# Performance work log

Hardware: AMD Instinct MI355X
Metric: run time of the kernel (lower is better)

The kernel has to match this reference:

```python
"""Hybrid interleaved decoder trunk: DEPTH residual layers alternating between
(A) a short gated depthwise-convolution mixer (LFM2 style) and
(B) forgetting attention (FoX style, data-dependent cumulative log-forget bias,
    QK-norm, no other positional encoding).
Each layer is one pre-RMSNorm mixer sub-layer whose single combined input
projection also yields a SiLU output-gate path (Mamba-block widening), followed by
one output projection added to the residual stream.

Inputs:
  x               (BATCH, SEQ, D_MODEL) float32
  conv_norm_g     (N_CONV, D_MODEL)
  conv_w_in       (N_CONV, D_MODEL, 4*D_MODEL)   columns = [B | C | x | gate]
  conv_w          (N_CONV, CONV_WIDTH, D_MODEL)  depthwise causal conv taps
  conv_w_out      (N_CONV, D_MODEL, D_MODEL)
  attn_norm_g     (N_ATTN, D_MODEL)
  attn_w_in       (N_ATTN, D_MODEL, 4*D_MODEL + N_HEADS) columns = [q | k | v | gate | forget]
  attn_b_f        (N_ATTN, N_HEADS)
  attn_q_norm_g   (N_ATTN, HEAD_DIM)
  attn_k_norm_g   (N_ATTN, HEAD_DIM)
  attn_w_out      (N_ATTN, D_MODEL, D_MODEL)
Output: (BATCH, SEQ, D_MODEL)
"""
import math
import jax, jax.numpy as jnp
from jax import lax

D_MODEL = 1024
BATCH = 1
SEQ = 16384
DEPTH = 2

N_MIXERS = 2
N_CONV = (DEPTH + 1) // 2
N_ATTN = DEPTH // 2
CONV_WIDTH = 3
HEAD_DIM = 64
N_HEADS = D_MODEL // HEAD_DIM
Q_BLOCK = 128
RMS_EPS = 1e-6


def _rmsnorm(x, g):
    xf = x.astype(jnp.float32)
    inv = lax.rsqrt(jnp.mean(xf * xf, axis=-1, keepdims=True) + RMS_EPS)
    return (xf * inv * g.astype(jnp.float32)).astype(x.dtype)


def _short_conv_layer(x, norm_g, w_in, conv_w, w_out):
    h = _rmsnorm(x, norm_g)
    proj = jnp.einsum('bsd,de->bse', h, w_in)
    b_g, c_g, xin, z = jnp.split(proj, 4, axis=-1)
    u = c_g * xin
    y = lax.conv_general_dilated(
        u, conv_w[:, None, :].astype(u.dtype),
        window_strides=(1,), padding=[(CONV_WIDTH - 1, 0)],
        dimension_numbers=('NWC', 'WIO', 'NWC'),
        feature_group_count=D_MODEL)
    y = b_g * y * jax.nn.silu(z)
    return x + jnp.einsum('bse,ed->bsd', y, w_out)


def _forgetting_attention(q, k, v, log_f):
    S = q.shape[2]
    c = jnp.cumsum(log_f, axis=-1)
    scale = 1.0 / math.sqrt(HEAD_DIM)
    kpos = jnp.arange(S)
    neg = jnp.finfo(jnp.float32).min

    def block(i):
        start = i * Q_BLOCK
        qb = lax.dynamic_slice_in_dim(q, start, Q_BLOCK, axis=2)
        cb = lax.dynamic_slice_in_dim(c, start, Q_BLOCK, axis=2)
        s = jnp.einsum('bhqd,bhkd->bhqk', qb, k) * scale
        s = s + cb[..., :, None] - c[..., None, :]
        qpos = start + jnp.arange(Q_BLOCK)
        s = jnp.where(kpos[None, :] <= qpos[:, None], s, neg)
        p = jax.nn.softmax(s, axis=-1)
        return jnp.einsum('bhqk,bhkd->bhqd', p, v)

    out = lax.map(block, jnp.arange(S // Q_BLOCK))
    nb, b, h, qn, dh = out.shape
    return jnp.transpose(out, (1, 2, 0, 3, 4)).reshape(b, h, nb * qn, dh)


def _attn_layer(x, norm_g, w_in, b_f, q_g, k_g, w_out):
    B, S, D = x.shape
    h = _rmsnorm(x, norm_g)
    proj = jnp.einsum('bsd,de->bse', h, w_in)
    q = proj[..., 0 * D:1 * D]
    k = proj[..., 1 * D:2 * D]
    v = proj[..., 2 * D:3 * D]
    z = proj[..., 3 * D:4 * D]
    f_logit = proj[..., 4 * D:].astype(jnp.float32) + b_f.astype(jnp.float32)
    to_heads = lambda t: jnp.transpose(t.reshape(B, S, N_HEADS, HEAD_DIM), (0, 2, 1, 3))
    q = _rmsnorm(to_heads(q), q_g).astype(jnp.float32)
    k = _rmsnorm(to_heads(k), k_g).astype(jnp.float32)
    v = to_heads(v).astype(jnp.float32)
    log_f = jnp.transpose(jax.nn.log_sigmoid(f_logit), (0, 2, 1))
    o = _forgetting_attention(q, k, v, log_f)
    o = jnp.transpose(o, (0, 2, 1, 3)).reshape(B, S, D).astype(x.dtype)
    o = o * jax.nn.silu(z)
    return x + jnp.einsum('bse,ed->bsd', o, w_out)


def setup_inputs(seed: int = 0) -> dict:
    key = jax.random.key(seed)
    ks = jax.random.split(key, 12)
    D = D_MODEL
    s_d = D ** -0.5
    x = jax.random.normal(ks[0], (BATCH, SEQ, D), jnp.float32)
    conv_norm_g = 1.0 + 0.02 * jax.random.normal(ks[1], (N_CONV, D), jnp.float32)
    conv_w_in = jax.random.normal(ks[2], (N_CONV, D, 4 * D), jnp.float32) * s_d
    conv_w = jax.random.normal(ks[3], (N_CONV, CONV_WIDTH, D), jnp.float32) * (CONV_WIDTH ** -0.5)
    conv_w_out = jax.random.normal(ks[4], (N_CONV, D, D), jnp.float32) * s_d
    attn_norm_g = 1.0 + 0.02 * jax.random.normal(ks[5], (N_ATTN, D), jnp.float32)
    attn_w_in = jax.random.normal(ks[6], (N_ATTN, D, 4 * D + N_HEADS), jnp.float32) * s_d
    attn_b_f = jax.random.uniform(ks[7], (N_ATTN, N_HEADS), jnp.float32, 1.0, 4.0)
    attn_q_norm_g = 1.0 + 0.02 * jax.random.normal(ks[8], (N_ATTN, HEAD_DIM), jnp.float32)
    attn_k_norm_g = 1.0 + 0.02 * jax.random.normal(ks[9], (N_ATTN, HEAD_DIM), jnp.float32)
    attn_w_out = jax.random.normal(ks[10], (N_ATTN, D, D), jnp.float32) * s_d
    return {"x": x, "conv_norm_g": conv_norm_g, "conv_w_in": conv_w_in, "conv_w": conv_w,
            "conv_w_out": conv_w_out, "attn_norm_g": attn_norm_g, "attn_w_in": attn_w_in,
            "attn_b_f": attn_b_f, "attn_q_norm_g": attn_q_norm_g, "attn_k_norm_g": attn_k_norm_g,
            "attn_w_out": attn_w_out}


def reference(x, conv_norm_g, conv_w_in, conv_w, conv_w_out, attn_norm_g, attn_w_in,
              attn_b_f, attn_q_norm_g, attn_k_norm_g, attn_w_out):
    for i in range(DEPTH):
        j = i // N_MIXERS
        if i % N_MIXERS == 0:
            x = _short_conv_layer(x, conv_norm_g[j], conv_w_in[j], conv_w[j], conv_w_out[j])
        else:
            x = _attn_layer(x, attn_norm_g[j], attn_w_in[j], attn_b_f[j],
                            attn_q_norm_g[j], attn_k_norm_g[j], attn_w_out[j])
    return x
```

## Files before the change

kernel.hip:

```cpp
#include <hip/hip_runtime.h>
#include <hip/hip_cooperative_groups.h>
#include <cstdio>
#include <cstdint>
namespace cg = cooperative_groups;
namespace pg8 {
#define PG8_LAS __attribute__((address_space(3)))
typedef unsigned short bf16_t;
typedef short bf16x8 __attribute__((ext_vector_type(8)));
typedef float f32x4 __attribute__((ext_vector_type(4)));
typedef unsigned u32x4 __attribute__((ext_vector_type(4)));
constexpr int BM = 256, BK = 64, HALF = 128, HTB = HALF * BK * 2  , STAGE_BYTES = 8 * HTB, NXCD = 8, WGM = 8;

__host__ __device__ __forceinline__ int lds_byte(int r, int c) { const int st = (r >> 4) * 2 + (c >> 5), rr = r & 15, cc = c & 31, ob = rr * 64 + cc * 2; return st * 1024 + (ob ^ (((ob >> 9) & 1) << 5)); }
__host__ __device__ __forceinline__ void stage_rc(int b, int& R, int& C) { const int st = b / 1024, sb = b % 1024, swz = sb ^ (((sb >> 9) & 1) << 5); R = (st >> 1) * 16 + swz / 64; C = (st & 1) * 32 + (swz % 64) / 2; }
__host__ __device__ __forceinline__ int perm32(int rho) { const int n = rho >> 4, i = rho & 15; return 8 * (i >> 2) + 4 * n + (i & 3); }

struct Unit { int pm, pn; };
struct Gemm { const bf16_t* A; const bf16_t* Bt; int M, N, K; };

struct StaticOrder {
    int nM, nN, nwg, G, c;
    __host__ __device__ void init(int M, int N, int G_, int c_) { nM = M / BM; nN = N / BM; nwg = nM * nN; G = G_; c = c_; }
    __host__ __device__ bool next(int i, Unit& u) const {
        const long L = (long)i * G + c; if (L >= nwg) return false;
// ... 39 lines not shown
                up = uu;
                if (b == 0 && m == 0 && fr < 2) { *(f32x4*)(HU + ((size_t)u.pm * 2 + fr) * 1024 + d0) = uu; *(f32x4*)(HG + ((size_t)u.pm * 2 + fr) * 1024 + d0) = g; }
                else { u32x2 wy; wy.x = cvt_pk_bf16(y[0], y[1]); wy.y = cvt_pk_bf16(y[2], y[3]); *(u32x2*)(Y + (size_t)row * 1024 + d0) = wy; } } }
    }
};
struct EpiConvOut {
    static constexpr bool PERM = true, AFTER_DRAIN = false;
    const bf16_t* XN; const float* RMS0; const float* G0; bf16_t* X1B; float* SSQ;
    __device__ __forceinline__ void operator()(const f32x4 (&acc)[2][2][4][2], const Unit& u, int wr, int wc, int fr, int fq) const {
        const int row0 = u.pm * BM + wr * 64 + fr, col0 = u.pn * BM + wc * 32 + 8 * fq;
        f32x4 gi[2][2];
#pragma unroll
        for (int bj = 0; bj < 2; ++bj)
#pragma unroll
            for (int n = 0; n < 2; ++n) { const f32x4 gg = *(const f32x4*)(G0 + col0 + bj * HALF + n * 4); gi[bj][n] = (f32x4){1.0f / gg[0], 1.0f / gg[1], 1.0f / gg[2], 1.0f / gg[3]}; }
#pragma unroll
        for (int ai = 0; ai < 2; ++ai)
#pragma unroll
            for (int m = 0; m < 4; ++m) { const int row = row0 + ai * HALF + m * 16; float s = 0.f; const float rms = RMS0[row];
#pragma unroll
                for (int bj = 0; bj < 2; ++bj) { const size_t off = (size_t)row * 1024 + col0 + bj * HALF;
                    const u32x4 xw = *(const u32x4*)(XN + off);
                    const f32x4 x0 = {__uint_as_float(xw.x << 16), __uint_as_float(xw.x & 0xffff0000u), __uint_as_float(xw.y << 16), __uint_as_float(xw.y & 0xffff0000u)};
                    const f32x4 x1 = {__uint_as_float(xw.z << 16), __uint_as_float(xw.z & 0xffff0000u), __uint_as_float(xw.w << 16), __uint_as_float(xw.w & 0xffff0000u)};
                    const f32x4 v0 = x0 * gi[bj][0] * rms + acc[ai][bj][m][0], v1 = x1 * gi[bj][1] * rms + acc[ai][bj][m][1];
                    s += ((v0[0] * v0[0] + v0[1] * v0[1]) + (v0[2] * v0[2] + v0[3] * v0[3])) + ((v1[0] * v1[0] + v1[1] * v1[1]) + (v1[2] * v1[2] + v1[3] * v1[3]));
                    u32x4 w; w.x = cvt_pk_bf16(v0[0], v0[1]); w.y = cvt_pk_bf16(v0[2], v0[3]); w.z = cvt_pk_bf16(v1[0], v1[1]); w.w = cvt_pk_bf16(v1[2], v1[3]); *(u32x4*)(X1B + off) = w; }
                s += __shfl_xor(s, 16); s += __shfl_xor(s, 32);
                if (fq == 0) SSQ[(size_t)row * 16 + u.pn * 4 + wc] = s; }
    }
};
struct EpiAttnIn {
    static constexpr bool PERM = true, AFTER_DRAIN = false;
    bf16_t* Q; bf16_t* K; bf16_t* V; bf16_t* SZ; const float* SSQ; const float* gq; const float* gk; float qscale;
    __device__ __forceinline__ void operator()(const f32x4 (&acc)[2][2][4][2], const Unit& u, int wr, int wc, int fr, int fq) const {
        const int kind = u.pn >> 2, hb = (u.pn & 3) * 4 + wc, row0 = u.pm * BM + wr * 64 + fr, col0 = hb * 64 + 8 * fq;
        bf16_t* base = kind == 0 ? Q : kind == 1 ? K : kind == 2 ? V : SZ;
        const float* g = kind == 0 ? gq : gk; const float post = kind == 0 ? qscale : 1.0f;
        f32x4 gv[2][2];
#pragma unroll
        for (int bj = 0; bj < 2; ++bj)
#pragma unroll
            for (int n = 0; n < 2; ++n) gv[bj][n] = *(const f32x4*)(g + 32 * bj + 8 * fq + 4 * n);
        float rsv[2][4];
#pragma unroll
        for (int ai = 0; ai < 2; ++ai)
#pragma unroll
            for (int m = 0; m < 4; ++m) { const f32x4 sa = *((const f32x4*)(SSQ + (size_t)(row0 + ai * HALF + m * 16) * 16) + fq); rsv[ai][m] = (sa[0] + sa[1]) + (sa[2] + sa[3]); }
#pragma unroll
        for (int ai = 0; ai < 2; ++ai)
#pragma unroll
            for (int m = 0; m < 4; ++m) { float ss = rsv[ai][m]; ss += __shfl_xor(ss, 16); ss += __shfl_xor(ss, 32); rsv[ai][m] = __builtin_amdgcn_rsqf(ss * (1.0f / 1024.0f) + 1e-6f); }
#pragma unroll
        for (int ai = 0; ai < 2; ++ai)
#pragma unroll
            for (int m = 0; m < 4; ++m) { const int row = row0 + ai * HALF + m * 16;
                const float rs = rsv[ai][m];
                f32x4 v[2][2];
#pragma unroll
                for (int bj = 0; bj < 2; ++bj)
#pragma unroll
                    for (int n = 0; n < 2; ++n) v[bj][n] = acc[ai][bj][m][n] * rs;
                if (kind < 2) { float hs = 0.f;
#pragma unroll
                    for (int bj = 0; bj < 2; ++bj)
#pragma unroll
                        for (int n = 0; n < 2; ++n) { const f32x4 x = v[bj][n]; hs += (x[0] * x[0] + x[1] * x[1]) + (x[2] * x[2] + x[3] * x[3]); }
                    hs += __shfl_xor(hs, 16); hs += __shfl_xor(hs, 32);
                    const float r = __builtin_amdgcn_rsqf(hs * (1.0f / 64.0f) + 1e-6f) * post;
#pragma unroll
                    for (int bj = 0; bj < 2; ++bj)
#pragma unroll
                        for (int n = 0; n < 2; ++n) v[bj][n] = v[bj][n] * r * gv[bj][n];
                } else if (kind == 3) {
#pragma unroll
                    for (int bj = 0; bj < 2; ++bj)
#pragma unroll
                        for (int n = 0; n < 2; ++n)
#pragma unroll
                            for (int e = 0; e < 4; ++e) v[bj][n][e] = v[bj][n][e] * sigmoid_f(v[bj][n][e]);
                }
#pragma unroll
                for (int bj = 0; bj < 2; ++bj) { u32x4 w; w.x = cvt_pk_bf16(v[bj][0][0], v[bj][0][1]); w.y = cvt_pk_bf16(v[bj][0][2], v[bj][0][3]); w.z = cvt_pk_bf16(v[bj][1][0], v[bj][1][1]); w.w = cvt_pk_bf16(v[bj][1][2], v[bj][1][3]);
                    const size_t off = (kind == 1 || kind == 2) ? ((size_t)hb * 16384 + row) * 64 + 8 * fq + 32 * bj
                                                                 : (size_t)row * 1024 + col0 + 32 * bj;
                    *(u32x4*)(base + off) = w; } }
    }
};
struct EpiOut {
    static constexpr bool PERM = true, AFTER_DRAIN = false;
    const bf16_t* X1B; float* OUT;
    __device__ __forceinline__ void operator()(const f32x4 (&acc)[2][2][4][2], const Unit& u, int wr, int wc, int fr, int fq) const {
        const int row0 = u.pm * BM + wr * 64 + fr, col0 = u.pn * BM + wc * 32 + 8 * fq;
#pragma unroll
        for (int ai = 0; ai < 2; ++ai)
#pragma unroll
            for (int m = 0; m < 4; ++m)
#pragma unroll
                for (int bj = 0; bj < 2; ++bj) { const size_t off = (size_t)(row0 + ai * HALF + m * 16) * 1024 + col0 + bj * HALF; const u32x4 w = *(const u32x4*)(X1B + off);
                    const f32x4 b0 = {__uint_as_float(w.x << 16), __uint_as_float(w.x & 0xffff0000u), __uint_as_float(w.y << 16), __uint_as_float(w.y & 0xffff0000u)};
                    const f32x4 b1 = {__uint_as_float(w.z << 16), __uint_as_float(w.z & 0xffff0000u), __uint_as_float(w.w << 16), __uint_as_float(w.w & 0xffff0000u)};
                    __builtin_nontemporal_store(b0 + acc[ai][bj][m][0], (f32x4*)(OUT + off)); __builtin_nontemporal_store(b1 + acc[ai][bj][m][1], (f32x4*)(OUT + off + 4)); }
    }
};

template <class Epi, class Sched, bool ALIGN_EPI = false, bool SP2 = false>
__device__ __forceinline__ void gemm_phase(PG8_LAS unsigned char* lds, const Gemm g, const Sched& S, const Epi& E) {
    int tid_ = threadIdx.x; asm volatile("" : "+v"(tid_));
    const int tid = tid_, wid = __builtin_amdgcn_readfirstlane(tid >> 6), lane = tid & 63, wr = wid >> 2, wc = wid & 3, fr = lane & 15, fq = lane >> 4;
    const int K = g.K, nt = K / BK;
    unsigned voffA[2], voffB[2];
#pragma unroll
    for (int i = 0; i < 2; ++i) { int R, C; stage_rc(tid * 16 + i * 8192, R, C); const int Rb = Epi::PERM ? ((R & ~31) + perm32(R & 31)) : R;
        voffA[i] = (unsigned)(R * K + C) * 2u; voffB[i] = (unsigned)(Rb * K + C) * 2u; }
    const size_t kstep = (size_t)(BK * 2);
    const size_t hstep = (size_t)HALF * K * 2;
    const size_t tstep = 2 * hstep;
    const unsigned ldsw = (unsigned)wid * 1024u;
    const int aoff = lds_byte(wr * 64 + fr, fq * 8), boff = lds_byte(wc * 32 + fr, fq * 8);
#define PG8_SA(b, h) (((b) * 2 + (h)) * HTB)
#define PG8_SB(b, h) ((4 + (b) * 2 + (h)) * HTB)
#define PG8_STAGE(bufoff, gbase, voff) do { _Pragma("unroll") for (int _i = 0; _i < 2; ++_i) \
        __builtin_amdgcn_global_load_lds((const unsigned*)((const char*)(gbase) + (voff)[_i]), (PG8_LAS unsigned*)(lds + (bufoff) + ldsw + _i * 8192), 16, 0, 0); } while (0)
#define PG8_LDA(dst, b, h) do { _Pragma("unroll") for (int m = 0; m < 4; ++m) _Pragma("unroll") for (int k = 0; k < 2; ++k) dst[m][k] = *(const PG8_LAS bf16x8*)(lds + PG8_SA(b, h) + aoff + m * 2048 + k * 1024); } while (0)
#define PG8_LDB(dst, b, h) do { _Pragma("unroll") for (int n = 0; n < 2; ++n) _Pragma("unroll") for (int k = 0; k < 2; ++k) dst[n][k] = *(const PG8_LAS bf16x8*)(lds + PG8_SB(b, h) + boff + n * 2048 + k * 1024); } while (0)
#define PG8_MMA(ai, bj, At, Bt) do { __builtin_amdgcn_s_setprio(1); _Pragma("unroll") for (int m = 0; m < 4; ++m) _Pragma("unroll") for (int n = 0; n < 2; ++n) _Pragma("unroll") for (int k = 0; k < 2; ++k) \
        acc[ai][bj][m][n] = __builtin_amdgcn_mfma_f32_16x16x32_bf16(Bt[n][k], At[m][k], acc[ai][bj][m][n], 0, 0, 0); __builtin_amdgcn_s_setprio(0); } while (0)
#define PG8_WAIT_V(n) asm volatile("s_waitcnt vmcnt(" #n ")" ::: "memory")
#define PG8_WAIT_L(n) asm volatile("s_waitcnt lgkmcnt(" #n ")" ::: "memory")
#define PG8_BAR __builtin_amdgcn_s_barrier()
#define PG8_SCHED __builtin_amdgcn_sched_barrier(0)
    Unit cur, nxt; int ui = 0;
    if (!S.next(0, cur)) return;
    f32x4 acc[2][2][4][2];
#pragma unroll
    for (int a = 0; a < 2; ++a)
#pragma unroll
        for (int b = 0; b < 2; ++b)
#pragma unroll
            for (int m = 0; m < 4; ++m)
#pragma unroll
                for (int n = 0; n < 2; ++n) acc[a][b][m][n] = (f32x4){0.f, 0.f, 0.f, 0.f};
    bf16x8 At[4][2], B0[2][2], B1[2][2];
    const char* cA = (const char*)g.A + (size_t)cur.pm * tstep; const char* cB = (const char*)g.Bt + (size_t)cur.pn * tstep;
    S.a_ready(cur);
    if constexpr (SP2) {
        PG8_STAGE(PG8_SB(0, 0), cB, voffB); PG8_STAGE(PG8_SB(0, 1), cB + hstep, voffB); PG8_STAGE(PG8_SA(0, 0), cA, voffA); PG8_STAGE(PG8_SA(0, 1), cA + hstep, voffA);
        if (wr == 1) PG8_BAR;
        PG8_WAIT_V(2); PG8_BAR;
        PG8_STAGE(PG8_SB(1, 0), cB + kstep, voffB); PG8_STAGE(PG8_SA(1, 0), cA + kstep, voffA); PG8_STAGE(PG8_SB(1, 1), cB + hstep + kstep, voffB);
        PG8_WAIT_V(6); PG8_BAR;
    } else {
        PG8_STAGE(PG8_SB(0, 0), cB, voffB); PG8_STAGE(PG8_SA(0, 0), cA, voffA); PG8_STAGE(PG8_SB(0, 1), cB + hstep, voffB); PG8_STAGE(PG8_SA(0, 1), cA + hstep, voffA);
        if (wr == 1) PG8_BAR;
        PG8_WAIT_V(4); PG8_BAR;
        PG8_STAGE(PG8_SB(1, 0), cB + kstep, voffB); PG8_STAGE(PG8_SA(1, 0), cA + kstep, voffA); PG8_STAGE(PG8_SB(1, 1), cB + hstep + kstep, voffB);
        PG8_WAIT_V(6); PG8_BAR;
    }
    for (;;) {
        const bool has_next = S.next(ui + 1, nxt);
        const char* nA = has_next ? (const char*)g.A + (size_t)nxt.pm * tstep : cA; const char* nB = has_next ? (const char*)g.Bt + (size_t)nxt.pn * tstep : cB;
        for (int t = 0; t < nt; t += 2) {
            const bool last = (t == nt - 2);
            const char* a1 = cA + (size_t)(t + 1) * kstep;
            const char* a2 = last ? nA : cA + (size_t)(t + 2) * kstep; const char* b2 = last ? nB : cB + (size_t)(t + 2) * kstep;
            const char* a3 = a2 + kstep; const char* b3 = b2 + kstep;
            if (last && has_next) S.a_ready(nxt);
            if constexpr (SP2) {
            PG8_LDB(B0, 0, 0); PG8_LDB(B1, 0, 1); PG8_SCHED; PG8_LDA(At, 0, 0); PG8_STAGE(PG8_SA(1, 1), a1 + hstep, voffA);
// ... 89 lines not shown
__device__ __forceinline__ void qkt(f32x16&p0,f32x16&p1,const char*Kslot,const bf16x8*qr,const f32x16&negm,int r32,int hi){
  const char*kb=Kslot+hi*1024+r32*16;
  #pragma unroll
  for(int d0=0;d0<4;++d0){
    const bf16x8 b0=*reinterpret_cast<const bf16x8*>(kb+d0*2048);
    const bf16x8 b1=*reinterpret_cast<const bf16x8*>(kb+d0*2048+512);
    if(d0==0){p0=__builtin_amdgcn_mfma_f32_32x32x16_bf16(b0,qr[0],negm,0,0,0);p1=__builtin_amdgcn_mfma_f32_32x32x16_bf16(b1,qr[0],negm,0,0,0);}
    else{p0=__builtin_amdgcn_mfma_f32_32x32x16_bf16(b0,qr[d0],p0,0,0,0);p1=__builtin_amdgcn_mfma_f32_32x32x16_bf16(b1,qr[d0],p1,0,0,0);}}
}
typedef short v4i16_t __attribute__((ext_vector_type(4)));
__device__ __forceinline__ void kload8(bf16x8*kf,lds_cptr kp){
  kf[0]=*(const __attribute__((address_space(3))) bf16x8*)(kp);      kf[1]=*(const __attribute__((address_space(3))) bf16x8*)(kp+512);
  kf[2]=*(const __attribute__((address_space(3))) bf16x8*)(kp+2048); kf[3]=*(const __attribute__((address_space(3))) bf16x8*)(kp+2560);
  kf[4]=*(const __attribute__((address_space(3))) bf16x8*)(kp+4096); kf[5]=*(const __attribute__((address_space(3))) bf16x8*)(kp+4608);
  kf[6]=*(const __attribute__((address_space(3))) bf16x8*)(kp+6144); kf[7]=*(const __attribute__((address_space(3))) bf16x8*)(kp+6656);
}
__device__ __forceinline__ void kload2(bf16x8*kf,lds_cptr kp,int j){ kf[2*j]=*(const __attribute__((address_space(3))) bf16x8*)(kp+j*2048); kf[2*j+1]=*(const __attribute__((address_space(3))) bf16x8*)(kp+j*2048+512); }
__device__ __forceinline__ s16x4 vtr(lds_cptr p){ return __builtin_bit_cast(s16x4,__builtin_amdgcn_ds_read_tr16_b64_v4i16((__attribute__((address_space(3))) v4i16_t*)p)); }
__device__ __forceinline__ float rowmax(const f32x16&p0,const f32x16&p1){
  float a=max3f(p0[0],p0[1],p1[0]),b=max3f(p0[2],p0[3],p1[1]);a=max3f(a,p1[2],p1[3]);
  #pragma unroll
  for(int r=4;r<16;r+=4){a=max3f(a,p0[r],p0[r+1]);b=max3f(b,p0[r+2],p0[r+3]);a=max3f(a,p1[r],p1[r+1]);b=max3f(b,p1[r+2],p1[r+3]);}
  const float m=max2f(a,b);
  auto rr=__builtin_amdgcn_permlane32_swap(__float_as_uint(m),__float_as_uint(m),false,false);
  return max2f(__uint_as_float(rr[0]),__uint_as_float(rr[1]));
}
__device__ __forceinline__ void pv(f32x16*o,int vb,bf16x8 pa0,bf16x8 pa1,bf16x8 pa2,bf16x8 pa3){
  #pragma unroll
  for(int d0=0;d0<2;++d0){s16x4 lo[4],hi[4];
    #pragma unroll
    for(int ks=0;ks<4;++ks){
      asm volatile("ds_read_b64_tr_b16 %0,%1 offset:%c2":"=&v"(lo[ks]):"v"(vb),"i"(d0*4096+ks*1024):"memory");
      asm volatile("ds_read_b64_tr_b16 %0,%1 offset:%c2":"=&v"(hi[ks]):"v"(vb),"i"(d0*4096+ks*1024+512):"memory");}
    asm volatile("s_waitcnt lgkmcnt(0)":::"memory");SBAR();
    #define PK(k) (bf16x8){lo[k][0],lo[k][1],lo[k][2],lo[k][3],hi[k][0],hi[k][1],hi[k][2],hi[k][3]}
    o[d0]=__builtin_amdgcn_mfma_f32_32x32x16_bf16(pa0,PK(0),o[d0],0,0,0);
    o[d0]=__builtin_amdgcn_mfma_f32_32x32x16_bf16(pa1,PK(1),o[d0],0,0,0);
    o[d0]=__builtin_amdgcn_mfma_f32_32x32x16_bf16(pa2,PK(2),o[d0],0,0,0);
    o[d0]=__builtin_amdgcn_mfma_f32_32x32x16_bf16(pa3,PK(3),o[d0],0,0,0);
    #undef PK
  }
}

#ifndef ATTN_STORE16
#define ATTN_STORE16(p,v) (*(u32x4*)(p)=(v))
#endif
typedef float f32x4v __attribute__((ext_vector_type(4)));
__device__ __forceinline__ void attn_tables(int h,int qb,const float*__restrict__ TOT,float negTH,int ui,char*shm,int lane){
  typedef __attribute__((address_space(3))) float lds_f; typedef __attribute__((address_space(3))) int lds_i;
  const lds_cptr shmL=(lds_cptr)shm; lds_f* rtab=(lds_f*)(shmL+LDS_RT)+ui*256; lds_i* tsw=(lds_i*)(shmL+LDS_RT+8192);
  const int j0=4*qb; const float* tp=TOT+h*(SEQ/KVBLK); const int base=j0-1-4*lane;
  const float v0=base>=0?tp[base>=0?base:0]:0.f, v1=base-1>=0?tp[base-1>=0?base-1:0]:0.f, v2=base-2>=0?tp[base-2>=0?base-2:0]:0.f, v3=base-3>=0?tp[base-3>=0?base-3:0]:0.f;
  const float s0=v0,s1=s0+v1,s2=s1+v2,s3=s2+v3; float inc=s3;
  _Pragma("unroll") for(int o=1;o<64;o<<=1){const float y=__shfl_up(inc,o); if(lane>=o)inc+=y;}
  const float off=inc-s3; const float S0=off+s0,S1=off+s1,S2=off+s2,S3=off+s3;
  int cnt=((base>=0&&(S0-v0)>=negTH)?1:0)+((base-1>=0&&(S1-v1)>=negTH)?1:0)+((base-2>=0&&(S2-v2)>=negTH)?1:0)+((base-3>=0&&(S3-v3)>=negTH)?1:0);
  _Pragma("unroll") for(int o=1;o<64;o<<=1)cnt+=__shfl_xor(cnt,o);
  if(base>=0)rtab[base]=-S0; if(base-1>=0)rtab[base-1]=-S1; if(base-2>=0)rtab[base-2]=-S2; if(base-3>=0)rtab[base-3]=-S3;
  if(lane==0){const float a=tp[j0],b2=tp[j0+1],c=tp[j0+2]; rtab[j0]=0.f; rtab[j0+1]=a; rtab[j0+2]=a+b2; rtab[j0+3]=a+b2+c; tsw[ui]=(j0-cnt)&~1;}
}
__device__ __forceinline__ void attn_tables_fin(int qb,float v0,float v1,float v2,float v3,float a,float b2,float c,float negTH,int ui,char*shm,int lane){
  typedef __attribute__((address_space(3))) float lds_f; typedef __attribute__((address_space(3))) int lds_i;
  const lds_cptr shmL=(lds_cptr)shm; lds_f* rtab=(lds_f*)(shmL+LDS_RT)+ui*256; lds_i* tsw=(lds_i*)(shmL+LDS_RT+8192);
  const int j0=4*qb; const int base=j0-1-4*lane;
  const float s0=v0,s1=s0+v1,s2=s1+v2,s3=s2+v3; float inc=s3;
  _Pragma("unroll") for(int o=1;o<64;o<<=1){const float y=__shfl_up(inc,o); if(lane>=o)inc+=y;}
  const float off=inc-s3; const float S0=off+s0,S1=off+s1,S2=off+s2,S3=off+s3;
  int cnt=((base>=0&&(S0-v0)>=negTH)?1:0)+((base-1>=0&&(S1-v1)>=negTH)?1:0)+((base-2>=0&&(S2-v2)>=negTH)?1:0)+((base-3>=0&&(S3-v3)>=negTH)?1:0);
  _Pragma("unroll") for(int o=1;o<64;o<<=1)cnt+=__shfl_xor(cnt,o);
  if(base>=0)rtab[base]=-S0; if(base-1>=0)rtab[base-1]=-S1; if(base-2>=0)rtab[base-2]=-S2; if(base-3>=0)rtab[base-3]=-S3;
  if(lane==0){ rtab[j0]=0.f; rtab[j0+1]=a; rtab[j0+2]=a+b2; rtab[j0+3]=a+b2+c; tsw[ui]=(j0-cnt)&~1;}
}
__device__ __forceinline__ float bflo(unsigned w){return __uint_as_float(w<<16);} __device__ __forceinline__ float bfhi(unsigned w){return __uint_as_float(w&0xffff0000u);}
template<int THRL> __device__ __forceinline__ void attn_unit(int h,int qb,const bf16*Q,const bf16*__restrict__ K,const bf16*__restrict__ V,const bf16*__restrict__ SZ,bf16*O,const float*__restrict__ CL,int ui,unsigned*ctr,const float*__restrict__ TOT,float negTH,const __attribute__((address_space(3))) int*hor,char*shm){
  int tid_=threadIdx.x; asm volatile("":"+v"(tid_)); const int tid=tid_,lane=tid&63,r32=lane&31,hi=lane>>5; const int wid=__builtin_amdgcn_readfirstlane(tid>>6);
  const int q0=qb*QB;
  typedef __attribute__((address_space(3))) float lds_f; typedef __attribute__((address_space(3))) int lds_i;
  const lds_cptr shmL=(lds_cptr)shm;
  lds_f* c2l=(lds_f*)(shmL+LDS_C2); const lds_f* rtab=(const lds_f*)(shmL+LDS_RT)+ui*256; const lds_i* tsw=(const lds_i*)(shmL+LDS_RT+8192);
  const int ts=__builtin_amdgcn_readfirstlane(tsw[ui]);
  const lds_cptr c2p=shmL+LDS_C2+hi*16;
  const long rowbase=0;
  const bf16*Qw=Q+(long)(q0+wid*QBLK)*DM+h*D;
  const bf16*Kh=K+((long)h*SEQ+(long)ts*KVBLK)*D,*Vh=V+((long)h*SEQ+(long)ts*KVBLK)*D;
  #define INITLD(P0,P1,t) do{ const __attribute__((address_space(3))) f32x4v* cp_=(const __attribute__((address_space(3))) f32x4v*)(c2p+(t)*256); \
    _Pragma("unroll") for(int g_=0;g_<4;++g_){ const f32x4v a_=cp_[2*g_], b_=cp_[8+2*g_]; \
      P0[4*g_]=a_[0];P0[4*g_+1]=a_[1];P0[4*g_+2]=a_[2];P0[4*g_+3]=a_[3]; P1[4*g_]=b_[0];P1[4*g_+1]=b_[1];P1[4*g_+2]=b_[2];P1[4*g_+3]=b_[3]; } }while(0)
  #define INITSUB(P0,P1) do{ const float nm_=-mhat; _Pragma("unroll") for(int r=0;r<16;++r){P0[r]=nm_-P0[r];P1[r]=nm_-P1[r];} }while(0)
  #define CBIAS(P0,P1,t) do{ const __attribute__((address_space(3))) f32x4v* cp_=(const __attribute__((address_space(3))) f32x4v*)(c2p+(t)*256); \
    _Pragma("unroll") for(int g_=0;g_<4;++g_){ const f32x4v a_=cp_[2*g_], b_=cp_[8+2*g_]; \
      P0[4*g_]-=a_[0];P0[4*g_+1]-=a_[1];P0[4*g_+2]-=a_[2];P0[4*g_+3]-=a_[3]; P1[4*g_]-=b_[0];P1[4*g_+1]-=b_[1];P1[4*g_+2]-=b_[2];P1[4*g_+3]-=b_[3]; SBAR(); } }while(0)
  const unsigned lds0=(unsigned)(uintptr_t)shm;
  float*wsf=(float*)(shm+LDS_WS)+wid*64;
  const bf16*ksrc=Kh+(long)lane*D+wid*8;
  const bf16*vsrc=Vh+(long)(16*(wid&3)+(lane>>2))*D+(wid>>2)*32+(lane&3)*8;
  const unsigned kdst=lds0+LDS_K+wid*1024, vdst=lds0+LDS_V+wid*1024;
  #define DMA_K(t,slot) glds16(ksrc+(long)(t)*KVBLK*D,(unsigned)__builtin_amdgcn_readfirstlane(kdst+(slot)))
  #define DMA_V(t,slot) glds16(vsrc+(long)(t)*KVBLK*D,(unsigned)__builtin_amdgcn_readfirstlane(vdst+(slot)))
  const int vb0=(int)(lds0+LDS_V)+((lane>>4)&1)*32+(lane&3)*8+(4*hi+((lane&15)>>2))*64;
  const char*Kbase=shm+LDS_K; bf16x8 kf[8];
  const lds_cptr shm3=(lds_cptr)shm; const lds_cptr kp0=shm3+LDS_K+hi*1024+r32*16; const lds_cptr vp0=shm3+LDS_V+((lane>>4)&1)*32+(lane&3)*8+(4*hi+((lane&15)>>2))*64;
  const int NT=(q0+QB)/KVBLK-ts;
  DMA_K(0,0);DMA_V(0,0);DMA_K(1,SLOTB);
  bf16x8 qr[4];
  #pragma unroll
  for(int d0=0;d0<4;++d0)qr[d0]=*reinterpret_cast<const bf16x8*>(&Qw[(long)r32*DM+d0*16+hi*8]);
  float mhat=0.f,l_reg=0.f;f32x16 o[2];o[0]=f32x16{};o[1]=f32x16{};const f32x16 zero16=f32x16{};
  const int qrel=wid*QBLK+r32;
  #define CMASK(P0,P1,t) do{int jb_=(t)-(NT-4); if(jb_>=0)cmask(P0,P1,jb_,qrel,hi);}while(0)
  bool resc=false;
  #define START(P0,P1) do{ const float rm=rowmax(P0,P1); resc=false; \
    { const float dl=rm; mhat=fadd_s(mhat,dl); \
      _Pragma("unroll") for(int r=0;r<16;++r){P0[r]=fsub_s(P0[r],dl);P1[r]=fsub_s(P1[r],dl);} \
      } \
    _Pragma("unroll") for(int r=0;r<16;++r)P0[r]=__builtin_amdgcn_exp2f(P0[r]); }while(0)
  #define RESC() do{ if(resc){ asm volatile("s_waitcnt lgkmcnt(0)":::"memory"); \
      _Pragma("unroll") for(int d_=0;d_<2;++d_) _Pragma("unroll") for(int r=0;r<16;++r)o[d_][r]*=wsf[crow(r,hi)]; } }while(0)
  f32x16 pA0,pA1,pB0,pB1;
  int sl_prev=0,sl_cur=0,sl_next=SLOTB;
  #define ROT() do{sl_prev=sl_cur;sl_cur=sl_next;sl_next=(sl_next==(NSLOT-1)*SLOTB)?0:sl_next+SLOTB;}while(0)
  DMA_K(2,2*SLOTB);
  { const float* clp=CL+(long)h*SEQ+ts*KVBLK; const int n=(q0+QB)-ts*KVBLK;
    for(int i0=tid;i0<n;i0+=4*NW*64){ float cv[4];
      _Pragma("unroll") for(int j=0;j<4;++j){ const int i=i0+j*NW*64; cv[j]=clp[i<n?i:0]; }
      _Pragma("unroll") for(int j=0;j<4;++j){ const int i=i0+j*NW*64; if(i<n) c2l[i]=(cv[j]+rtab[(ts*KVBLK+i)>>6])*1.4426950408889634f; } } }
  unsigned nraw=0u; if(wid==0&&lane==0)nraw=__hip_atomic_fetch_add(ctr,1u,__ATOMIC_RELAXED,__HIP_MEMORY_SCOPE_AGENT);
  WAIT_BAR(3);
  qkt(pA0,pA1,Kbase,qr,zero16,r32,hi);asm volatile("s_nop 15\n\ts_nop 7":"+v"(pA0),"+v"(pA1));CBIAS(pA0,pA1,0);CMASK(pA0,pA1,0);
  START(pA0,pA1);
  _Pragma("unroll") for(int r=0;r<16;++r)pA1[r]=__builtin_amdgcn_exp2f(pA1[r]);
  INITLD(pB0,pB1,1); INITSUB(pB0,pB1);
  WAIT_BAR(0);
  DMA_K(3,0);DMA_V(1,SLOTB);
  ROT();
  kload8(kf,kp0+sl_cur);
  WAIT_BAR(2);
  s16x4 vlo[8],vhi[8]; u32x4 pw0,pw1,pw2,pw3;
  #define PKW(P,B) cvtpk_s(P[B],P[B+1])
  #define PAF(k) __builtin_bit_cast(bf16x8,pw##k)
  #define VFR(i) (bf16x8){vlo[i][0],vlo[i][1],vlo[i][2],vlo[i][3],vhi[i][0],vhi[i][1],vhi[i][2],vhi[i][3]}
  #define PIN(x) asm volatile("":"+v"(x))
  #define MX3(a,b,c) __builtin_fmaxf(__builtin_fmaxf((a),(b)),(c))
  #define GAPA(MF,A0,A1,A2,A3,W0,W1,PW) do{ MF; sacc+=A0; sacc+=A1; sacc+=A2; sacc+=A3; PIN(sacc); W0; W1; PIN(PW); SBAR(); }while(0)
  #define EX(v) __builtin_amdgcn_exp2f(v)
  #define GAPB(MF,X,B) do{ MF; X[B]=EX(X[B]); X[B+1]=EX(X[B+1]); X[B+2]=EX(X[B+2]); X[B+3]=EX(X[B+3]); PIN(X); SBAR(); }while(0)
  #define VRD(i) do{ vlo[i]=vtr(vp_+(((i)>>2)*4096+((i)&3)*1024)); vhi[i]=vtr(vp_+(((i)>>2)*4096+((i)&3)*1024+512)); }while(0)
  #define KRD(G,j) do{ if(G){ kload2(kf,kp0+sl_next,j); SBAR(); } }while(0)
  #define STEP(C0,C1,P0,P1,t,GK,GV,GL,ZL) do{ SBAR(); \
    const lds_cptr vp_=vp0+sl_prev; \
    VRD(0); SBAR(); float sacc=(P0[0]+P0[1]); \
    GAPA(C0=__builtin_amdgcn_mfma_f32_32x32x16_bf16(kf[0],qr[0],C0,0,0,0), P0[2],P0[3],P0[4],P0[5],     pw0[0]=PKW(P0,0), pw0[1]=PKW(P0,2), pw0); \
    VRD(4); SBAR(); GAPA(C1=__builtin_amdgcn_mfma_f32_32x32x16_bf16(kf[1],qr[0],C1,0,0,0), P0[6],P0[7],P0[8],P0[9],     pw0[2]=PKW(P0,4), pw0[3]=PKW(P0,6), pw0); \
    VRD(1); SBAR(); GAPA(C0=__builtin_amdgcn_mfma_f32_32x32x16_bf16(kf[2],qr[1],C0,0,0,0),   P0[10],P0[11],P0[12],P0[13], pw1[0]=PKW(P0,8), pw1[1]=PKW(P0,10), pw1); \
    VRD(5); SBAR(); GAPA(C1=__builtin_amdgcn_mfma_f32_32x32x16_bf16(kf[3],qr[1],C1,0,0,0),   P0[14],P0[15],P1[0],P1[1],   pw1[2]=PKW(P0,12),pw1[3]=PKW(P0,14), pw1); \
    VRD(2); SBAR(); GAPA(C0=__builtin_amdgcn_mfma_f32_32x32x16_bf16(kf[4],qr[2],C0,0,0,0),   P1[2],P1[3],P1[4],P1[5],     pw2[0]=PKW(P1,0), pw2[1]=PKW(P1,2), pw2); \
    VRD(6); SBAR(); GAPA(C1=__builtin_amdgcn_mfma_f32_32x32x16_bf16(kf[5],qr[2],C1,0,0,0),   P1[6],P1[7],P1[8],P1[9],     pw2[2]=PKW(P1,4), pw2[3]=PKW(P1,6), pw2); \
    VRD(3); SBAR(); GAPA(C0=__builtin_amdgcn_mfma_f32_32x32x16_bf16(kf[6],qr[3],C0,0,0,0),   P1[10],P1[11],P1[12],P1[13], pw3[0]=PKW(P1,8), pw3[1]=PKW(P1,10), pw3); \
    VRD(7); SBAR(); GAPA(C1=__builtin_amdgcn_mfma_f32_32x32x16_bf16(kf[7],qr[3],C1,0,0,0),   P1[14],P1[15],0.f,0.f,       pw3[2]=PKW(P1,12),pw3[3]=PKW(P1,14), pw3); \
    l_reg+=sacc; \
    if(GK){DMA_K((t)+3,sl_cur);} if(GV){DMA_V((t)+1,sl_next);} \
    CMASK(C0,C1,t); \
    { float a=MX3(C0[0],C0[1],C1[0]),b=MX3(C0[2],C0[3],C1[1]); a=MX3(a,C1[2],C1[3]); \
      _Pragma("unroll") for(int r=4;r<16;r+=4){a=MX3(a,C0[r],C0[r+1]);b=MX3(b,C0[r+2],C0[r+3]);a=MX3(a,C1[r],C1[r+1]);b=MX3(b,C1[r+2],C1[r+3]);} \
      float rm=__builtin_fmaxf(a,b); { auto rr=__builtin_amdgcn_permlane32_swap(__float_as_uint(rm),__float_as_uint(rm),false,false); rm=__builtin_fmaxf(__uint_as_float(rr[0]),__uint_as_float(rr[1])); } \
      resc=false; \
      if(__builtin_expect(__any(rm>(float)THRL),0)){ const float dl=__builtin_fmaxf(rm,0.f); mhat+=dl; \
        _Pragma("unroll") for(int r=0;r<16;++r){C0[r]-=dl;C1[r]-=dl;} \
        const float f=__builtin_amdgcn_exp2f(-dl); l_reg*=f; if(hi==0)wsf[r32]=f; resc=true; } } \
    SBAR(); \
    if(GL){INITLD(P0,P1,(t)+1);} if(ZL){ _Pragma("unroll") for(int i_=0;i_<4;++i_) zg[i_]=*(const u32x4*)(Zw+(long)(i_*8)*DM); } SBAR(); \
    GAPB(o[0]=__builtin_amdgcn_mfma_f32_32x32x16_bf16(PAF(0),VFR(0),o[0],0,0,0), C0,0); \
    GAPB(o[1]=__builtin_amdgcn_mfma_f32_32x32x16_bf16(PAF(0),VFR(4),o[1],0,0,0), C0,4); \
    KRD(GL,0); GAPB(o[0]=__builtin_amdgcn_mfma_f32_32x32x16_bf16(PAF(1),VFR(1),o[0],0,0,0), C0,8); \
    KRD(GL,1); GAPB(o[1]=__builtin_amdgcn_mfma_f32_32x32x16_bf16(PAF(1),VFR(5),o[1],0,0,0), C0,12); \
    KRD(GL,2); GAPB(o[0]=__builtin_amdgcn_mfma_f32_32x32x16_bf16(PAF(2),VFR(2),o[0],0,0,0), C1,0); \
    KRD(GL,3); GAPB(o[1]=__builtin_amdgcn_mfma_f32_32x32x16_bf16(PAF(2),VFR(6),o[1],0,0,0), C1,4); \
    GAPB(o[0]=__builtin_amdgcn_mfma_f32_32x32x16_bf16(PAF(3),VFR(3),o[0],0,0,0), C1,8); \
    GAPB(o[1]=__builtin_amdgcn_mfma_f32_32x32x16_bf16(PAF(3),VFR(7),o[1],0,0,0), C1,12); \
    if(GL){INITSUB(P0,P1);} \
    }while(0)
  u32x4 zg[4]; const bf16*Zw=nullptr;
// ... 211 lines not shown
        if (nloc == 0u) { xcd_barrier_complete(bar, b.x, nloc, nx); b.st[0] = nloc; b.st[1] = nx; }
        const unsigned old = xb_add(&bar[XB_XSUB(b.x)], 1u);
        const unsigned gen = old / nloc;
        if (old + 1u == (gen + 1u) * nloc) {
            __builtin_amdgcn_fence(__ATOMIC_RELEASE, "agent");
            asm volatile("s_waitcnt vmcnt(0)" ::: "memory");
            const unsigned og = xb_add(&bar[XB_TOP], 1u);
            const unsigned tg = og / nx;
            if (og + 1u == (tg + 1u) * nx) xb_add(&bar[XB_TOPGEN], 1u);
            else XB_SPIN(xb_ld(&bar[XB_TOPGEN]) == tg, bar);
            __builtin_amdgcn_fence(__ATOMIC_ACQUIRE, "agent");
            xb_add(&bar[XB_XGEN(b.x)], 1u);
            asm volatile("s_waitcnt vmcnt(0)" ::: "memory");
        } else {
            XB_SPIN(xb_ld(&bar[XB_XGEN(b.x)]) == gen, bar);
            __builtin_amdgcn_fence(__ATOMIC_ACQUIRE, "agent");
            asm volatile("s_waitcnt vmcnt(0)" ::: "memory");
        }
    }
    __syncthreads();
}

struct Args { const float* in[11]; float* out; unsigned char* ws; int cg_seams; int pad; };

__global__ void __launch_bounds__(NWAVES * 64, 2) fwd_megakernel(Args args) {
    extern __shared__ __attribute__((aligned(16))) unsigned char lds[];
    cg::grid_group grid = cg::this_grid();
    LAS unsigned char* ldsL = (LAS unsigned char*)lds;
    const int tid = threadIdx.x, lane = tid & 63, wave = __builtin_amdgcn_readfirstlane(tid >> 6);
    const int G = gridDim.x; const int bx = blockIdx.x; const int vcu = (G % 8 == 0) ? (bx % 8) * (G / 8) + bx / 8 : bx;
    unsigned char* ws = args.ws;
    const float* x = args.in[0]; const float* conv_norm_g = args.in[1]; const float* conv_w_in = args.in[2]; const float* conv_w = args.in[3]; const float* conv_w_out = args.in[4];
    const float* attn_norm_g = args.in[5]; const float* attn_w_in = args.in[6]; const float* attn_b_f = args.in[7]; const float* q_g = args.in[8]; const float* k_g = args.in[9]; const float* attn_w_out = args.in[10];
    float* out = args.out;
    bf16 *W1t = (bf16*)(ws + WS_W1), *W2t = (bf16*)(ws + WS_W2), *W3t = (bf16*)(ws + WS_W3), *W4t = (bf16*)(ws + WS_W4), *Wft = (bf16*)(ws + WS_WF);
    float *SSQ = (float*)(ws + WS_SSQ), *CL = (float*)(ws + WS_CL), *TOT = (float*)(ws + WS_TOT);
    bf16 *XN = (bf16*)(ws + WS_XN), *Y = (bf16*)(ws + WS_Y), *X1B = (bf16*)(ws + WS_X1B);
    float *RMS0 = (float*)(ws + WS_RMS0);
    float *HU = (float*)(ws + WS_HU), *HG = (float*)(ws + WS_HG), *TU = (float*)(ws + WS_TU);
    bf16 *Qb = (bf16*)(ws + WS_Q), *Kb = (bf16*)(ws + WS_K), *Vb = (bf16*)(ws + WS_V), *SZ = (bf16*)(ws + WS_SZ), *OG = (bf16*)(ws + WS_OG);

    volatile LAS unsigned* MISC = (volatile LAS unsigned*)(ldsL + LDS_BYTES - 64);
    if (tid == 0) { MISC[0] = 0u; MISC[1] = 0u; }
    __syncthreads();
    const XcdBarrier bar = xcd_barrier_post((unsigned*)(ws + WS_CTL), MISC);
    {
        LAS float* scr = (LAS float*)(ldsL + RING_OFF + wave * 16384);
        const int gw = vcu * NWAVES + wave, NGW = G * NWAVES;
        constexpr int I1 = (D / 64) * (NIN / 32), I2 = (D / 64) * (D / 32), I3 = I1, I4 = I2, NITEMS = I1 + I2 + I3 + I4;
        for (int it = gw; it < NITEMS; it += NGW) {
            int r = it;
            if (r < I1) { p0_transpose_item<1>(conv_w_in, D, NIN, NIN, nullptr, W1t, scr, r, lane); continue; } r -= I1;
            if (r < I2) { p0_transpose_item<0>(conv_w_out, D, D, D, nullptr, W2t, scr, r, lane); continue; } r -= I2;
            if (r < I3) { p0_transpose_item<2>(attn_w_in, D, LDW3, NIN, attn_norm_g, W3t, scr, r, lane); continue; } r -= I3;
            p0_transpose_item<0>(attn_w_out, D, D, D, nullptr, W4t, scr, r, lane);
        }
        for (int i = gw * 64 + lane; i < H * D; i += NGW * 64) { const int h = i >> 10, k = i & 1023; Wft[i] = (bf16)f2bf(attn_w_in[(size_t)k * LDW3 + NIN + h] * attn_norm_g[k]); }
        for (int m = gw; m < SEQ; m += 4 * NGW) rms_4rows_to_bf16(x + (size_t)m * D, conv_norm_g, XN + (size_t)m * D, (size_t)NGW * D, lane, RMS0 + m, NGW);
    }
    if (args.cg_seams) grid.sync(); else xcd_barrier(bar);

    {
        pg8::Gemm g{XN, W1t, SEQ, NIN, D}; pg8::StaticOrder S; S.init(SEQ, NIN, G, bx);
        pg8::EpiConvIn E{Y, HU, HG, TU, conv_w, (LAS float*)(ldsL + RING_BYTES)};
        pg8::gemm_phase<pg8::EpiConvIn, pg8::StaticOrder, true, true>(ldsL + RING_OFF, g, S, E);
    }
    if (args.cg_seams) grid.sync(); else xcd_barrier(bar);

    {
        pg8::Gemm g{Y, W2t, SEQ, D, D}; pg8::StaticOrder S; S.init(SEQ, D, G, bx);
        { pg8::Unit pu; for (int i = 0; S.next(i, pu); ++i) { const int r = tid >> 8, ch = (tid & 255) * 4, pm = pu.pm;
              const f32x4 u0 = *(const f32x4*)(HU + ((size_t)pm * 2 + 0) * D + ch), u1 = *(const f32x4*)(HU + ((size_t)pm * 2 + 1) * D + ch), gz = *(const f32x4*)(HG + ((size_t)pm * 2 + r) * D + ch);
              f32x4 t0 = (f32x4){0.f, 0.f, 0.f, 0.f}, t1 = t0; if (pm > 0) { t0 = *(const f32x4*)(TU + ((size_t)(pm - 1) * 2 + 0) * D + ch); t1 = *(const f32x4*)(TU + ((size_t)(pm - 1) * 2 + 1) * D + ch); }
              const f32x4 w0 = *(const f32x4*)(conv_w + ch), w1 = *(const f32x4*)(conv_w + D + ch), w2 = *(const f32x4*)(conv_w + 2 * D + ch);
              const f32x4 y = r == 0 ? gz * (w0 * t0 + w1 * t1 + w2 * u0) : gz * (w0 * t1 + w1 * u0 + w2 * u1);
              unsigned long long o = (unsigned long long)pk2(y.x, y.y) | ((unsigned long long)pk2(y.z, y.w) << 32);
              *(unsigned long long*)(Y + ((size_t)pm * 256 + r) * D + ch) = o; }
          asm volatile("s_waitcnt vmcnt(0)" ::: "memory"); __syncthreads(); }
        pg8::EpiConvOut E{XN, RMS0, conv_norm_g, X1B, SSQ};
        pg8::gemm_phase<pg8::EpiConvOut, pg8::StaticOrder, true, true>(ldsL + RING_OFF, g, S, E);
    }
    if (args.cg_seams) grid.sync(); else xcd_barrier(bar);

    {
        typedef float f32x4m __attribute__((ext_vector_type(4)));
        LAS float* part = (LAS float*)(ldsL + RING_OFF);
        for (int chunk = bx; chunk < SEQ / 64; chunk += G) {
            const int t0 = chunk * 64, fr = lane & 15, fq = lane >> 4;
            const f32x4* sp = (const f32x4*)(SSQ + (size_t)(t0 + lane) * 16); const f32x4 sa = sp[0], sb = sp[1], sc = sp[2], sd = sp[3];
            f32x4m acc[4];
#pragma unroll
            for (int rb = 0; rb < 4; ++rb) acc[rb] = (f32x4m){0.f, 0.f, 0.f, 0.f};
#pragma unroll
            for (int ks = 0; ks < 4; ++ks) { const int k0 = wave * 128 + ks * 32 + fq * 8;
                const bf16x8 b = *(const bf16x8*)(Wft + (size_t)fr * D + k0);
#pragma unroll
                for (int rb = 0; rb < 4; ++rb) { const bf16x8 a = *(const bf16x8*)(X1B + (size_t)(t0 + rb * 16 + fr) * D + k0); acc[rb] = __builtin_amdgcn_mfma_f32_16x16x32_bf16(a, b, acc[rb], 0, 0, 0); } }
#pragma unroll
            for (int rb = 0; rb < 4; ++rb)
#pragma unroll
                for (int j = 0; j < 4; ++j) part[(wave * 64 + rb * 16 + fq * 4 + j) * 16 + fr] = acc[rb][j];
            __syncthreads();
            { const int row = t0 + lane;
              const float ss = ((sa[0] + sa[1]) + (sa[2] + sa[3])) + ((sb[0] + sb[1]) + (sb[2] + sb[3])) + ((sc[0] + sc[1]) + (sc[2] + sc[3])) + ((sd[0] + sd[1]) + (sd[2] + sd[3]));
              const float rs = 1.f / sqrtf(ss * (1.0f / 1024.0f) + RMS_EPS);
#pragma unroll
              for (int hh = 0; hh < 2; ++hh) { const int h = 2 * wave + hh; float v = 0.f;
#pragma unroll
                  for (int w = 0; w < 8; ++w) v += part[(w * 64 + lane) * 16 + h];
                  const float logit = v * rs + attn_b_f[h];
                  float lf = fminf(logit, 0.f) - 0.6931471805599453f * __builtin_amdgcn_logf(1.0f + __builtin_amdgcn_exp2f(-1.4426950408889634f * fabsf(logit)));
#pragma unroll
                  for (int o = 1; o < 64; o <<= 1) { const float y = __shfl_up(lf, o); if (lane >= o) lf += y; }
                  CL[(size_t)h * SEQ + row] = lf; if (lane == 63) TOT[h * (SEQ / 64) + chunk] = lf; } }
            asm volatile("s_waitcnt lgkmcnt(0)" ::: "memory"); __builtin_amdgcn_s_barrier(); asm volatile("" ::: "memory");
        }
    }
    {
        pg8::Gemm g{X1B, W3t, SEQ, NIN, D}; pg8::StaticOrder S; S.init(SEQ, NIN, G, bx);
        pg8::EpiAttnIn E{Qb, Kb, Vb, SZ, SSQ, q_g, k_g, attn_body::C2};
        pg8::gemm_phase<pg8::EpiAttnIn, pg8::StaticOrder, true, true>(ldsL + RING_OFF, g, S, E);
    }
        LAS int* hor = (LAS int*)(ldsL + HOR_OFF);
        float mq = 0.f, mk = 0.f;
        for (int i = 0; i < HD; ++i) { mq = fmaxf(mq, fabsf(q_g[i])); mk = fmaxf(mk, fabsf(k_g[i])); }
        const float negTH = -(20.0f + 2.0f * 8.2f * mq * mk);
        if (tid < H) { const float me = attn_b_f[tid]; int rank = 0;
            for (int h2 = 0; h2 < H; ++h2) { const float o = attn_b_f[h2]; rank += ((o > me) || (o == me && h2 < tid)) ? 1 : 0; }
            hor[rank] = tid; }
        unsigned* ctr = (unsigned*)(ws + WS_CTL) + CW_QUEUE;
        unsigned first_raw = 0u; if (wave == 0 && lane == 0) first_raw = __hip_atomic_fetch_add(ctr, 1u, __ATOMIC_RELAXED, __HIP_MEMORY_SCOPE_AGENT);
    if (args.cg_seams) grid.sync(); else xcd_barrier(bar);

    {
        LAS int* idw = (LAS int*)(ldsL + RING_OFF + attn_body::LDS_RT + 8192 + 32);
        if (wave == 0) { const int nxt = __builtin_amdgcn_readfirstlane((int)first_raw);
            if (nxt < attn_body::NUNITS) attn_body::attn_tables(__builtin_amdgcn_readfirstlane(hor[nxt >> 6]), 63 - (nxt & 63), TOT, negTH, 0, (char*)lds + RING_OFF, lane);
            if (lane == 0) idw[0] = nxt; }
        __syncthreads();
        for (int k = 0;; ++k) { const int cur = __builtin_amdgcn_readfirstlane(idw[k & 1]); if (cur >= attn_body::NUNITS) break;
            const int h = __builtin_amdgcn_readfirstlane(hor[cur >> 6]), qb = 63 - (cur & 63);
            attn_body::attn_unit<60>(h, qb, (const attn_body::bf16*)Qb, (const attn_body::bf16*)Kb, (const attn_body::bf16*)Vb, (const attn_body::bf16*)SZ, (attn_body::bf16*)OG, CL, k & 1, ctr, TOT, negTH, hor, (char*)lds + RING_OFF); }
    }
    if (args.cg_seams) grid.sync(); else xcd_barrier(bar);

    {
        pg8::Gemm g{OG, W4t, SEQ, D, D}; pg8::StaticOrder S; S.init(SEQ, D, G, bx);
        pg8::EpiOut E{X1B, out};
        pg8::gemm_phase<pg8::EpiOut, pg8::StaticOrder, true, true>(ldsL + RING_OFF, g, S, E);
    }
}

extern "C" void kernel_launch(void* const* d_in, const int* in_sizes, int n_in, void* d_out, int out_size, void* d_ws, size_t ws_size, hipStream_t stream) {
    static int grid = 0;
    if (grid == 0) {
        if (n_in != 11 ||   false || in_sizes[0] != SEQ * D || out_size != SEQ * D || ws_size < WS_END) { fprintf(stderr, "kernel_launch: unexpected shapes (n_in %d, in0 %d, out %d, ws %zu); nothing launched\n", n_in, n_in > 0 ? in_sizes[0] : -1, out_size, ws_size); grid = -1; return; }
        int dev = 0, cus = 0, per_cu = 0;
        if (hipGetDevice(&dev) != hipSuccess || hipDeviceGetAttribute(&cus, hipDeviceAttributeMultiprocessorCount, dev) != hipSuccess) { grid = -1; return; }
        if (hipFuncSetAttribute((const void*)fwd_megakernel, hipFuncAttributeMaxDynamicSharedMemorySize, LDS_BYTES) != hipSuccess) { fprintf(stderr, "kernel_launch: hipFuncSetAttribute failed\n"); grid = -1; return; }
        if (hipOccupancyMaxActiveBlocksPerMultiprocessor(&per_cu, (const void*)fwd_megakernel, NWAVES * 64, LDS_BYTES) != hipSuccess || per_cu < 1) { fprintf(stderr, "kernel_launch: occupancy query says %d\n", per_cu); per_cu = 1; }
        (void)hipGetLastError();
        grid = cus; if (grid * NWAVES < H * (SEQ / 256)) { fprintf(stderr, "kernel_launch: needs >= 128 CUs\n"); grid = -1; return; }
    }
    if (grid < 0) return;
    if (hipMemsetAsync((char*)d_ws + WS_CTL, 0, CTL_ZERO_BYTES, stream) != hipSuccess) { fprintf(stderr, "kernel_launch: hipMemsetAsync failed\n"); return; }
    Args a{};
    for (int i = 0; i < 11; ++i) a.in[i] = (const float*)d_in[i];
    a.out = (float*)d_out; a.ws = (unsigned char*)d_ws; a.cg_seams = 0; a.pad = 0;
    void* kargs[] = {&a};
    hipError_t e = hipLaunchCooperativeKernel((const void*)fwd_megakernel, dim3(grid), dim3(NWAVES * 64), kargs, LDS_BYTES, stream);
    if (e != hipSuccess) fprintf(stderr, "kernel_launch: cooperative launch failed: %s (grid %d)\n", hipGetErrorString(e), grid);
}
```

Measured before the change: 467.0 us.

## Store Q/K/V token-major and split forget-gate work by block parity

The attention-input epilogue now writes Q/K/V in token-major (row*1024) layout instead of head-major, and the attention kernel's K/V pointers and DMA strides change to match (stride DM instead of D). The forget-gate logit/cumsum pass becomes conditional on block parity: even blocks run it before the input GEMM and odd blocks after it. The aim is simpler epilogue stores and staggering the small gate pass against the GEMM to reduce phase imbalance. The cost is strided K/V reads in attention (128B rows at 2KB stride), which may hurt DMA efficiency, and the odd/even loops still share chunk indices with stride G.

```diff
diff --git a/kernel.hip b/kernel.hip
--- a/kernel.hip
+++ b/kernel.hip
@@ -145,9 +145,7 @@
                 }
 #pragma unroll
                 for (int bj = 0; bj < 2; ++bj) { u32x4 w; w.x = cvt_pk_bf16(v[bj][0][0], v[bj][0][1]); w.y = cvt_pk_bf16(v[bj][0][2], v[bj][0][3]); w.z = cvt_pk_bf16(v[bj][1][0], v[bj][1][1]); w.w = cvt_pk_bf16(v[bj][1][2], v[bj][1][3]);
-                    const size_t off = (kind == 1 || kind == 2) ? ((size_t)hb * 16384 + row) * 64 + 8 * fq + 32 * bj
-                                                                 : (size_t)row * 1024 + col0 + 32 * bj;
-                    *(u32x4*)(base + off) = w; } }
+                    *(u32x4*)(base + (size_t)row * 1024 + col0 + 32 * bj) = w; } }
     }
 };
 struct EpiOut {
@@ -403,7 +401,7 @@
   const lds_cptr c2p=shmL+LDS_C2+hi*16;
   const long rowbase=0;
   const bf16*Qw=Q+(long)(q0+wid*QBLK)*DM+h*D;
-  const bf16*Kh=K+((long)h*SEQ+(long)ts*KVBLK)*D,*Vh=V+((long)h*SEQ+(long)ts*KVBLK)*D;
+  const bf16*Kh=K+(long)ts*KVBLK*DM+h*D,*Vh=V+(long)ts*KVBLK*DM+h*D;
   #define INITLD(P0,P1,t) do{ const __attribute__((address_space(3))) f32x4v* cp_=(const __attribute__((address_space(3))) f32x4v*)(c2p+(t)*256); \
     _Pragma("unroll") for(int g_=0;g_<4;++g_){ const f32x4v a_=cp_[2*g_], b_=cp_[8+2*g_]; \
       P0[4*g_]=a_[0];P0[4*g_+1]=a_[1];P0[4*g_+2]=a_[2];P0[4*g_+3]=a_[3]; P1[4*g_]=b_[0];P1[4*g_+1]=b_[1];P1[4*g_+2]=b_[2];P1[4*g_+3]=b_[3]; } }while(0)
@@ -413,11 +411,11 @@
       P0[4*g_]-=a_[0];P0[4*g_+1]-=a_[1];P0[4*g_+2]-=a_[2];P0[4*g_+3]-=a_[3]; P1[4*g_]-=b_[0];P1[4*g_+1]-=b_[1];P1[4*g_+2]-=b_[2];P1[4*g_+3]-=b_[3]; SBAR(); } }while(0)
   const unsigned lds0=(unsigned)(uintptr_t)shm;
   float*wsf=(float*)(shm+LDS_WS)+wid*64;
-  const bf16*ksrc=Kh+(long)lane*D+wid*8;
-  const bf16*vsrc=Vh+(long)(16*(wid&3)+(lane>>2))*D+(wid>>2)*32+(lane&3)*8;
+  const bf16*ksrc=Kh+(long)lane*DM+wid*8;
+  const bf16*vsrc=Vh+(long)(16*(wid&3)+(lane>>2))*DM+(wid>>2)*32+(lane&3)*8;
   const unsigned kdst=lds0+LDS_K+wid*1024, vdst=lds0+LDS_V+wid*1024;
-  #define DMA_K(t,slot) glds16(ksrc+(long)(t)*KVBLK*D,(unsigned)__builtin_amdgcn_readfirstlane(kdst+(slot)))
-  #define DMA_V(t,slot) glds16(vsrc+(long)(t)*KVBLK*D,(unsigned)__builtin_amdgcn_readfirstlane(vdst+(slot)))
+  #define DMA_K(t,slot) glds16(ksrc+(long)(t)*KVBLK*DM,(unsigned)__builtin_amdgcn_readfirstlane(kdst+(slot)))
+  #define DMA_V(t,slot) glds16(vsrc+(long)(t)*KVBLK*DM,(unsigned)__builtin_amdgcn_readfirstlane(vdst+(slot)))
   const int vb0=(int)(lds0+LDS_V)+((lane>>4)&1)*32+(lane&3)*8+(4*hi+((lane&15)>>2))*64;
   const char*Kbase=shm+LDS_K; bf16x8 kf[8];
   const lds_cptr shm3=(lds_cptr)shm; const lds_cptr kp0=shm3+LDS_K+hi*1024+r32*16; const lds_cptr vp0=shm3+LDS_V+((lane>>4)&1)*32+(lane&3)*8+(4*hi+((lane&15)>>2))*64;
@@ -795,7 +793,7 @@
     }
     if (args.cg_seams) grid.sync(); else xcd_barrier(bar);
 
-    {
+    if ((bx & 1) == 0) {
         typedef float f32x4m __attribute__((ext_vector_type(4)));
         LAS float* part = (LAS float*)(ldsL + RING_OFF);
         for (int chunk = bx; chunk < SEQ / 64; chunk += G) {
@@ -833,6 +831,40 @@
         pg8::Gemm g{X1B, W3t, SEQ, NIN, D}; pg8::StaticOrder S; S.init(SEQ, NIN, G, bx);
         pg8::EpiAttnIn E{Qb, Kb, Vb, SZ, SSQ, q_g, k_g, attn_body::C2};
         pg8::gemm_phase<pg8::EpiAttnIn, pg8::StaticOrder, true, true>(ldsL + RING_OFF, g, S, E);
+    }
+    if ((bx & 1) != 0) {
+        typedef float f32x4m __attribute__((ext_vector_type(4)));
+        LAS float* part = (LAS float*)(ldsL + RING_OFF);
+        for (int chunk = bx; chunk < SEQ / 64; chunk += G) {
+            const int t0 = chunk * 64, fr = lane & 15, fq = lane >> 4;
+            const f32x4* sp = (const f32x4*)(SSQ + (size_t)(t0 + lane) * 16); const f32x4 sa = sp[0], sb = sp[1], sc = sp[2], sd = sp[3];
+            f32x4m acc[4];
+#pragma unroll
+            for (int rb = 0; rb < 4; ++rb) acc[rb] = (f32x4m){0.f, 0.f, 0.f, 0.f};
+#pragma unroll
+            for (int ks = 0; ks < 4; ++ks) { const int k0 = wave * 128 + ks * 32 + fq * 8;
+                const bf16x8 b = *(const bf16x8*)(Wft + (size_t)fr * D + k0);
+#pragma unroll
+                for (int rb = 0; rb < 4; ++rb) { const bf16x8 a = *(const bf16x8*)(X1B + (size_t)(t0 + rb * 16 + fr) * D + k0); acc[rb] = __builtin_amdgcn_mfma_f32_16x16x32_bf16(a, b, acc[rb], 0, 0, 0); } }
+#pragma unroll
+            for (int rb = 0; rb < 4; ++rb)
+#pragma unroll
+                for (int j = 0; j < 4; ++j) part[(wave * 64 + rb * 16 + fq * 4 + j) * 16 + fr] = acc[rb][j];
+            __syncthreads();
+            { const int row = t0 + lane;
+              const float ss = ((sa[0] + sa[1]) + (sa[2] + sa[3])) + ((sb[0] + sb[1]) + (sb[2] + sb[3])) + ((sc[0] + sc[1]) + (sc[2] + sc[3])) + ((sd[0] + sd[1]) + (sd[2] + sd[3]));
+              const float rs = 1.f / sqrtf(ss * (1.0f / 1024.0f) + RMS_EPS);
+#pragma unroll
+              for (int hh = 0; hh < 2; ++hh) { const int h = 2 * wave + hh; float v = 0.f;
+#pragma unroll
+                  for (int w = 0; w < 8; ++w) v += part[(w * 64 + lane) * 16 + h];
+                  const float logit = v * rs + attn_b_f[h];
+                  float lf = fminf(logit, 0.f) - 0.6931471805599453f * __builtin_amdgcn_logf(1.0f + __builtin_amdgcn_exp2f(-1.4426950408889634f * fabsf(logit)));
+#pragma unroll
+                  for (int o = 1; o < 64; o <<= 1) { const float y = __shfl_up(lf, o); if (lane >= o) lf += y; }
+                  CL[(size_t)h * SEQ + row] = lf; if (lane == 63) TOT[h * (SEQ / 64) + chunk] = lf; } }
+            asm volatile("s_waitcnt lgkmcnt(0)" ::: "memory"); __builtin_amdgcn_s_barrier(); asm volatile("" ::: "memory");
+        }
     }
         LAS int* hor = (LAS int*)(ldsL + HOR_OFF);
         float mq = 0.f, mk = 0.f;
```

After: 462.4 us. Within noise of the previous version (-1.0%).
